# Performance work log

Measured on AMD Instinct MI355X. Metric: run time of the kernel, lower is better.

The kernel has to match this reference:

```python
"""Hybrid decoder layer: parallel DSA-style indexer-selected sparse attention and
FoX-style forgetting attention over the same RMS-normalised input, merged by
per-channel sigmoid gates (Griffin-style) and one output projection, then a
SwiGLU FFN and a gated per-layer input embedding, then a final RMSNorm.

Inputs:  x (BATCH, SEQ, D_MODEL) f32, p (DEPTH, BATCH, SEQ, 256) f32,
         positions (BATCH, SEQ) int32, per-layer parameters stacked on DEPTH.
Output:  (BATCH, SEQ, D_MODEL).
"""
import jax
import jax.numpy as jnp
from jax import lax
import numpy as np

D_MODEL = 2048
BATCH = 2
SEQ = 4096
DEPTH = 1

HEAD_DIM = 128
HA = 8
HA_KV = 2
H_IDX = 16
D_IDX = 64
TOPK_MAX = 256
HB = 8
ROPE_THETA = 500000.0
ROT_A = HEAD_DIM // 4
ROT_IDX = D_IDX // 4
Q_BLOCK = 128
D_FF = -(-8 * D_MODEL // (3 * 256)) * 256
D_PLE = 256
EPS = 1e-6
NEG_INF = float('-inf')

SPLIT_SIZES = (
    HA * HEAD_DIM,
    HA_KV * HEAD_DIM,
    HA_KV * HEAD_DIM,
    H_IDX * D_IDX,
    D_IDX,
    H_IDX,
    HB * HEAD_DIM,
    HB * HEAD_DIM,
    HB * HEAD_DIM,
    HB,
    D_MODEL,
    D_MODEL,
)
N_IN = sum(SPLIT_SIZES)


def rmsnorm(x, g):
    xf = x.astype(jnp.float32)
    xf = xf * lax.rsqrt(jnp.mean(xf * xf, axis=-1, keepdims=True) + EPS)
    return (xf * g.astype(jnp.float32)).astype(x.dtype)


def partial_rope(x, pos, rot):
    half = rot // 2
    inv_freq = ROPE_THETA ** (-jnp.arange(half, dtype=jnp.float32) / half)
    ang = pos.astype(jnp.float32)[:, :, None] * inv_freq
    cos = jnp.cos(ang)[:, :, None, :]
    sin = jnp.sin(ang)[:, :, None, :]
    x1 = x[..., :half].astype(jnp.float32)
    x2 = x[..., half:rot].astype(jnp.float32)
    rotated = jnp.concatenate([x1 * cos - x2 * sin, x2 * cos + x1 * sin], axis=-1).astype(x.dtype)
    return jnp.concatenate([rotated, x[..., rot:]], axis=-1)


def to_blocks(a):
    b, t = a.shape[:2]
    return jnp.moveaxis(a.reshape(b, t // Q_BLOCK, Q_BLOCK, *a.shape[2:]), 1, 0)


def from_blocks(a):
    a = jnp.moveaxis(a, 0, 1)
    return a.reshape(a.shape[0], a.shape[1] * a.shape[2], *a.shape[3:])


def dsa_sparse_attention(q, k, v, q_idx, k_idx, w_idx, top_k):
    t_len = q.shape[1]
    group = HA // HA_KV
    scale = HEAD_DIM ** -0.5
    key_pos = jnp.arange(t_len)
    t_blocks = key_pos.reshape(t_len // Q_BLOCK, Q_BLOCK)
    gather = jax.vmap(lambda table, idx: table[idx])

    def block(args):
        qb, qib, wib, tb = args
        nb = qb.shape[0]
        dots = jnp.einsum('bqhd,bsd->bqhs', qib, k_idx).astype(jnp.float32)
        score = jnp.einsum('bqh,bqhs->bqs', wib.astype(jnp.float32), jax.nn.relu(dots))
        causal = key_pos[None, :] <= tb[:, None]
        score = jnp.where(causal[None], score, NEG_INF)
        _, sel = lax.top_k(score, top_k)
        valid = sel <= tb[None, :, None]
        k_sel = gather(k, sel)
        v_sel = gather(v, sel)
        qg = qb.reshape(nb, Q_BLOCK, HA_KV, group, HEAD_DIM)
        logits = jnp.einsum('bqngd,bqsnd->bqngs', qg, k_sel).astype(jnp.float32) * scale
        logits = jnp.where(valid[:, :, None, None, :], logits, NEG_INF)
        prob = jax.nn.softmax(logits, axis=-1).astype(v.dtype)
        out = jnp.einsum('bqngs,bqsnd->bqngd', prob, v_sel)
        return out.reshape(nb, Q_BLOCK, HA * HEAD_DIM)

    out = lax.map(block, (to_blocks(q), to_blocks(q_idx), to_blocks(w_idx), t_blocks))
    return from_blocks(out)


def forgetting_attention(q, k, v, log_fcum):
    t_len = q.shape[1]
    scale = HEAD_DIM ** -0.5
    key_pos = jnp.arange(t_len)
    t_blocks = key_pos.reshape(t_len // Q_BLOCK, Q_BLOCK)
    c_keys = jnp.swapaxes(log_fcum, 1, 2)

    def block(args):
        qb, cb, tb = args
        nb = qb.shape[0]
        logits = jnp.einsum('bqhd,bshd->bhqs', qb, k).astype(jnp.float32) * scale
        logits = logits + jnp.swapaxes(cb, 1, 2)[..., None] - c_keys[:, :, None, :]
        causal = key_pos[None, :] <= tb[:, None]
        logits = jnp.where(causal[None, None], logits, NEG_INF)
        prob = jax.nn.softmax(logits, axis=-1).astype(v.dtype)
        out = jnp.einsum('bhqs,bshd->bqhd', prob, v)
        return out.reshape(nb, Q_BLOCK, HB * HEAD_DIM)

    out = lax.map(block, (to_blocks(q), to_blocks(log_fcum), t_blocks))
    return from_blocks(out)


def setup_inputs(seed: int = 0) -> dict:
    key = jax.random.key(seed)
    ks = jax.random.split(key, 17)
    f32 = jnp.float32

    def normal(k, shape, fan_in):
        return jax.random.normal(k, shape, f32) * fan_in ** -0.5

    def gain(k, shape):
        return 1.0 + 0.05 * jax.random.normal(k, shape, f32)

    wa = HA * HEAD_DIM
    wb = HB * HEAD_DIM
    return {
        'x': jax.random.normal(ks[0], (BATCH, SEQ, D_MODEL), f32),
        'p': jax.random.normal(ks[1], (DEPTH, BATCH, SEQ, D_PLE), f32),
        'positions': jnp.broadcast_to(jnp.arange(SEQ, dtype=jnp.int32), (BATCH, SEQ)),
        'g_mix': gain(ks[2], (DEPTH, D_MODEL)),
        'w_in': normal(ks[3], (DEPTH, D_MODEL, N_IN), D_MODEL),
        'b_f': 1.0 + 0.5 * jax.random.normal(ks[4], (DEPTH, HB), f32),
        'w_o_a': normal(ks[5], (DEPTH, wa, D_MODEL), wa),
        'w_o_b': normal(ks[6], (DEPTH, wb, D_MODEL), wb),
        'w_out': normal(ks[7], (DEPTH, D_MODEL, D_MODEL), D_MODEL),
        'g_ffn': gain(ks[8], (DEPTH, D_MODEL)),
        'w_ffn_gate': normal(ks[9], (DEPTH, D_MODEL, D_FF), D_MODEL),
        'w_ffn_up': normal(ks[10], (DEPTH, D_MODEL, D_FF), D_MODEL),
        'w_ffn_down': normal(ks[11], (DEPTH, D_FF, D_MODEL), D_FF),
        'g_ple': gain(ks[12], (DEPTH, D_MODEL)),
        'w_ple_gate': normal(ks[13], (DEPTH, D_MODEL, D_MODEL), D_MODEL),
        'w_ple_proj': normal(ks[14], (DEPTH, D_PLE, D_MODEL), D_PLE),
        'g_final': gain(ks[15], (D_MODEL,)),
    }


def reference(x, p, positions, g_mix, w_in, b_f, w_o_a, w_o_b, w_out, g_ffn,
              w_ffn_gate, w_ffn_up, w_ffn_down, g_ple, w_ple_gate, w_ple_proj, g_final):
    b, t_len, _ = x.shape
    top_k = min(TOPK_MAX, t_len // 4)
    split_at = [int(s) for s in np.cumsum(SPLIT_SIZES)[:-1]]
    for i in range(DEPTH):
        h = rmsnorm(x, g_mix[i])
        proj = h @ w_in[i]
        (q_a, k_a, v_a, q_i, k_i, w_i, q_b, k_b, v_b, f_b, gate_a, gate_b) = jnp.split(proj, split_at, axis=-1)

        q_a = partial_rope(q_a.reshape(b, t_len, HA, HEAD_DIM), positions, ROT_A)
        k_a = partial_rope(k_a.reshape(b, t_len, HA_KV, HEAD_DIM), positions, ROT_A)
        v_a = v_a.reshape(b, t_len, HA_KV, HEAD_DIM)
        q_i = partial_rope(q_i.reshape(b, t_len, H_IDX, D_IDX), positions, ROT_IDX)
        k_i = partial_rope(k_i[:, :, None, :], positions, ROT_IDX)[:, :, 0, :]
        w_i = w_i * (H_IDX ** -0.5 * D_IDX ** -0.5)
        out_a = dsa_sparse_attention(q_a, k_a, v_a, q_i, k_i, w_i, top_k)

        log_f = jax.nn.log_sigmoid(f_b.astype(jnp.float32) + b_f[i].astype(jnp.float32))
        log_fcum = jnp.cumsum(log_f, axis=1)
        out_b = forgetting_attention(q_b.reshape(b, t_len, HB, HEAD_DIM),
                                     k_b.reshape(b, t_len, HB, HEAD_DIM),
                                     v_b.reshape(b, t_len, HB, HEAD_DIM), log_fcum)

        y_a = out_a @ w_o_a[i]
        y_b = out_b @ w_o_b[i]
        mixed = jax.nn.sigmoid(gate_a) * y_a + jax.nn.sigmoid(gate_b) * y_b
        x = x + mixed @ w_out[i]

        h = rmsnorm(x, g_ffn[i])
        x = x + (jax.nn.silu(h @ w_ffn_gate[i]) * (h @ w_ffn_up[i])) @ w_ffn_down[i]

        h = rmsnorm(x, g_ple[i])
        x = x + jax.nn.sigmoid(h @ w_ple_gate[i]) * (p[i] @ w_ple_proj[i])
    return rmsnorm(x, g_final)
```

## Files before the change

kernel.hip:

```cpp
#include <hip/hip_runtime.h>
#include <hip/hip_cooperative_groups.h>
#include <stdint.h>
#include <cstdio>

#define LAS __attribute__((address_space(3)))
typedef _Float16 h16;
typedef _Float16 h16x8 __attribute__((ext_vector_type(8)));
typedef _Float16 h16x4 __attribute__((ext_vector_type(4)));
typedef _Float16 h16x2 __attribute__((ext_vector_type(2)));
typedef float f32x4 __attribute__((ext_vector_type(4)));
typedef float f32x2 __attribute__((ext_vector_type(2)));
typedef unsigned u32x4 __attribute__((ext_vector_type(4)));
typedef unsigned u32x2 __attribute__((ext_vector_type(2)));
typedef unsigned long long u64;
__device__ __forceinline__ int lane_id() { int r; asm volatile("v_mbcnt_lo_u32_b32 %0, -1, 0\n\tv_mbcnt_hi_u32_b32 %0, -1, %0" : "=v"(r)); return r; }

constexpr int NBATCH = 2, T = 4096, MTOK = NBATCH * T, DM = 2048;
constexpr int HA = 8, HAKV = 2, HIDX = 16, DIDX = 64, HB = 8, HD = 128;
constexpr int N_IN = 9816, N_INP = 9984, DFF = 5632, DPLE = 256, TOPK = 256;
constexpr float EPS = 1e-6f;
constexpr float ATT_SCALE = 0.08838834764831845f;

constexpr size_t MiB = 1u << 20;
constexpr size_t WS_CTL = 0;
constexpr size_t WS_RS = 512 * 1024;
constexpr size_t WS_NORM = 640 * 1024;
constexpr size_t WS_ROPE = 1 * MiB;
constexpr size_t WS_LOGF = 3 * MiB + 512 * 1024;
constexpr size_t WS_MASK = 4 * MiB;
constexpr size_t WS_WIN = 8 * MiB;
constexpr size_t WS_OUTA = 8 * MiB, WS_OUTB = 24 * MiB, WS_P16 = 40 * MiB;
constexpr size_t WS_WOA = 47 * MiB, WS_WOB = 51 * MiB, WS_WOUT = 55 * MiB, WS_WGU = 63 * MiB, WS_WDN = 107 * MiB, WS_WPG = 129 * MiB, WS_WPP = 137 * MiB;
constexpr size_t WS_QA = 138 * MiB, WS_KA = 154 * MiB, WS_VA = 158 * MiB, WS_QI = 162 * MiB, WS_KI = 178 * MiB, WS_WI = 179 * MiB;
constexpr size_t WS_QB = 180 * MiB, WS_KB = 196 * MiB, WS_VB = 212 * MiB, WS_SIGA = 228 * MiB, WS_SIGB = 260 * MiB, WS_PART = 292 * MiB, WS_END = 328 * MiB;
constexpr size_t WS_MIXED = WS_QB;
constexpr size_t WS_H2 = WS_QA;
constexpr size_t WS_ACT = WS_QB;
constexpr size_t WS_PP = WS_QB;
constexpr int CW_SPLIT = 12288;
constexpr int CW_PANEL = 8192;
constexpr int CW_BAR = 4096;

namespace pg8 {
constexpr int BM = 256, BK = 64, HALF = 128, HTB = HALF * BK * 2, STAGE_BYTES = 8 * HTB, NXCD = 8, WGM = 4;
__host__ __device__ __forceinline__ int lds_byte(int r, int c) { const int st = (r >> 4) * 2 + (c >> 5), rr = r & 15, cc = c & 31, ob = rr * 64 + cc * 2; return st * 1024 + (ob ^ (((ob >> 9) & 1) << 5)); }
__host__ __device__ __forceinline__ int perm32(int rho) { const int n = rho >> 4, i = rho & 15; return 8 * (i >> 2) + 4 * n + (i & 3); }
__host__ __device__ __forceinline__ void stage_rc(int b, int& R, int& C) { const int st = b / 1024, sb = b % 1024, swz = sb ^ (((sb >> 9) & 1) << 5); R = (st >> 1) * 16 + swz / 64; C = (st & 1) * 32 + (swz % 64) / 2; }
struct Unit { int pm, pn; };
struct Gemm { const h16* A; const h16* Bt; int M, N, K; };
struct StaticOrder {
    int nM, nN, nwg, G, c;
    __host__ __device__ void init(int M, int N, int G_, int c_) { nM = M / BM; nN = N / BM; nwg = nM * nN; G = G_; c = c_; }
    __host__ __device__ bool next(int i, Unit& u) const {
        const long L = (long)i * G + c; if (L >= nwg) return false;
        int wgid = (int)L; { const int q = nwg / NXCD, r = nwg % NXCD, xcd = wgid % NXCD, off = wgid / NXCD; wgid = (xcd < r ? xcd * (q + 1) : r * (q + 1) + (xcd - r) * q) + off; }
        const int nig = WGM * nN, gid = wgid / nig, fm = gid * WGM, gsz = (nM - fm) < WGM ? (nM - fm) : WGM;
        u.pm = fm + ((wgid % nig) % gsz); u.pn = (wgid % nig) / gsz; return true;
    }
};
template <class Epi>
__device__ __forceinline__ void gemm_phase(LAS unsigned char* lds, const Gemm g, const StaticOrder& S, const Epi& E, int wv) {
    int tid = wv * 64 + lane_id(); asm volatile("" : "+v"(tid));
    const int wid = __builtin_amdgcn_readfirstlane(tid >> 6), lane = tid & 63, wr = wid >> 2, wc = wid & 3, fr = lane & 15, fq = lane >> 4;
    const int K = g.K, nt = K / BK;
    unsigned voffA[2], voffBp[2];
#pragma unroll
    for (int i = 0; i < 2; ++i) { int R, C; stage_rc(tid * 16 + i * 8192, R, C); voffA[i] = (unsigned)(R * K + C) * 2u; voffBp[i] = (unsigned)(((R & ~31) + perm32(R & 31)) * K + C) * 2u; }
    const size_t kstep = (size_t)(BK * 2);
    const size_t hstep = (size_t)HALF * K * 2;
    const size_t tstep = 2 * hstep;
    const unsigned ldsw = (unsigned)wid * 1024u;
    const int aoff = lds_byte(wr * 64 + fr, fq * 8), boff = lds_byte(wc * 32 + fr, fq * 8);
#define PG8_SA(b, h) (((b) * 2 + (h)) * HTB)
#define PG8_SB(b, h) ((4 + (b) * 2 + (h)) * HTB)
#define PG8_STAGE(bufoff, gbase) do { _Pragma("unroll") for (int _i = 0; _i < 2; ++_i) \
        __builtin_amdgcn_global_load_lds((const unsigned*)((const char*)(gbase) + voffA[_i]), (LAS unsigned*)(lds + (bufoff) + ldsw + _i * 8192), 16, 0, 0); } while (0)
#define PG8_STAGEB(bufoff, gbase, pf) do { _Pragma("unroll") for (int _i = 0; _i < 2; ++_i) \
        __builtin_amdgcn_global_load_lds((const unsigned*)((const char*)(gbase) + ((pf) ? voffBp[_i] : voffA[_i])), (LAS unsigned*)(lds + (bufoff) + ldsw + _i * 8192), 16, 0, 0); } while (0)
#define PG8_LDA(dst, b, h) do { _Pragma("unroll") for (int m = 0; m < 4; ++m) _Pragma("unroll") for (int k = 0; k < 2; ++k) dst[m][k] = *(const LAS h16x8*)(lds + PG8_SA(b, h) + aoff + m * 2048 + k * 1024); } while (0)
#define PG8_LDB(dst, b, h) do { _Pragma("unroll") for (int n = 0; n < 2; ++n) _Pragma("unroll") for (int k = 0; k < 2; ++k) dst[n][k] = *(const LAS h16x8*)(lds + PG8_SB(b, h) + boff + n * 2048 + k * 1024); } while (0)
#define PG8_MMA(ai, bj, At, Bt) do { __builtin_amdgcn_s_setprio(1); _Pragma("unroll") for (int m = 0; m < 4; ++m) _Pragma("unroll") for (int n = 0; n < 2; ++n) _Pragma("unroll") for (int k = 0; k < 2; ++k) \
        acc[ai][bj][m][n] = __builtin_amdgcn_mfma_f32_16x16x32_f16(Bt[n][k], At[m][k], acc[ai][bj][m][n], 0, 0, 0); __builtin_amdgcn_s_setprio(0); } while (0)
#define PG8_WAIT_V(n) asm volatile("s_waitcnt vmcnt(" #n ")" ::: "memory")
#define PG8_WAIT_L(n) asm volatile("s_waitcnt lgkmcnt(" #n ")" ::: "memory")
#define PG8_BAR __builtin_amdgcn_s_barrier()
#define PG8_SCHED __builtin_amdgcn_sched_barrier(0)
    Unit cur, nxt; int ui = 0;
    if (!S.next(0, cur)) return;
    f32x4 acc[2][2][4][2];
#pragma unroll
    for (int a = 0; a < 2; ++a)
#pragma unroll
        for (int b = 0; b < 2; ++b)
#pragma unroll
            for (int m = 0; m < 4; ++m)
#pragma unroll
                for (int n = 0; n < 2; ++n) acc[a][b][m][n] = (f32x4){0.f, 0.f, 0.f, 0.f};
    h16x8 At[4][2], B0[2][2], B1[2][2];
    const char* cA = (const char*)g.A + (size_t)cur.pm * tstep; const char* cB = (const char*)g.Bt + (size_t)cur.pn * tstep;
    bool pfc = Epi::perm(cur.pn);
    PG8_STAGEB(PG8_SB(0, 0), cB, pfc); PG8_STAGE(PG8_SA(0, 0), cA); PG8_STAGEB(PG8_SB(0, 1), cB + hstep, pfc); PG8_STAGE(PG8_SA(0, 1), cA + hstep);
    if (wr == 1) PG8_BAR;
    PG8_WAIT_V(4); PG8_BAR;
    PG8_STAGEB(PG8_SB(1, 0), cB + kstep, pfc); PG8_STAGE(PG8_SA(1, 0), cA + kstep); PG8_STAGEB(PG8_SB(1, 1), cB + hstep + kstep, pfc);
    PG8_WAIT_V(6); PG8_BAR;
    for (;;) {
        const bool has_next = S.next(ui + 1, nxt);
        const char* nA = has_next ? (const char*)g.A + (size_t)nxt.pm * tstep : cA; const char* nB = has_next ? (const char*)g.Bt + (size_t)nxt.pn * tstep : cB;
        const bool pfn = has_next ? Epi::perm(nxt.pn) : pfc;
        for (int t = 0; t < nt; t += 2) {
            const bool last = (t == nt - 2);
            const char* a1 = cA + (size_t)(t + 1) * kstep;
            const char* a2 = last ? nA : cA + (size_t)(t + 2) * kstep; const char* b2 = last ? nB : cB + (size_t)(t + 2) * kstep;
            const char* a3 = a2 + kstep; const char* b3 = b2 + kstep;
            const bool pf2 = last ? pfn : pfc;
            PG8_LDB(B0, 0, 0); PG8_SCHED; PG8_LDA(At, 0, 0); PG8_STAGE(PG8_SA(1, 1), a1 + hstep);
            PG8_WAIT_L(8); PG8_BAR; PG8_WAIT_L(0); PG8_MMA(0, 0, At, B0); PG8_BAR; PG8_SCHED;
            PG8_LDB(B1, 0, 1); PG8_STAGEB(PG8_SB(0, 0), b2, pf2);
            PG8_BAR; PG8_WAIT_L(0); PG8_MMA(0, 1, At, B1); PG8_BAR;
            PG8_LDA(At, 0, 1); PG8_STAGE(PG8_SA(0, 0), a2);
            PG8_BAR; PG8_WAIT_L(0); PG8_MMA(1, 0, At, B0); PG8_BAR; PG8_SCHED;
            PG8_STAGEB(PG8_SB(0, 1), b2 + hstep, pf2);
            PG8_WAIT_V(6); PG8_BAR; PG8_MMA(1, 1, At, B1); PG8_BAR;
            PG8_LDB(B0, 1, 0); PG8_SCHED; PG8_LDA(At, 1, 0); PG8_STAGE(PG8_SA(0, 1), a2 + hstep);
            PG8_WAIT_L(8); PG8_BAR; PG8_WAIT_L(0); PG8_MMA(0, 0, At, B0); PG8_BAR; PG8_SCHED;
            PG8_LDB(B1, 1, 1); PG8_STAGEB(PG8_SB(1, 0), b3, pf2);
            PG8_BAR; PG8_WAIT_L(0); PG8_MMA(0, 1, At, B1); PG8_BAR;
            PG8_LDA(At, 1, 1); PG8_STAGE(PG8_SA(1, 0), a3);
            PG8_BAR; PG8_WAIT_L(0); PG8_MMA(1, 0, At, B0); PG8_BAR; PG8_SCHED;
            PG8_STAGEB(PG8_SB(1, 1), b3 + hstep, pf2);
            PG8_WAIT_V(6); PG8_BAR; PG8_MMA(1, 1, At, B1); PG8_BAR;
        }
        if constexpr (!Epi::AFTER_DRAIN) E(acc, cur, wr, wc, fr, fq);
        if (!has_next) break;
#pragma unroll
        for (int a = 0; a < 2; ++a)
#pragma unroll
            for (int b = 0; b < 2; ++b)
#pragma unroll
                for (int m = 0; m < 4; ++m)
#pragma unroll
                    for (int n = 0; n < 2; ++n) acc[a][b][m][n] = (f32x4){0.f, 0.f, 0.f, 0.f};
        cur = nxt; cA = nA; cB = nB; pfc = pfn; ++ui;
    }
    PG8_WAIT_V(0);
    if (wr == 0) PG8_BAR;
    PG8_BAR;
    if constexpr (Epi::AFTER_DRAIN) E.fused(acc, cur, wr, wc, fr, fq, lane);
#undef PG8_SA
#undef PG8_SB
#undef PG8_STAGE
#undef PG8_STAGEB
#undef PG8_LDA
#undef PG8_LDB
#undef PG8_MMA
#undef PG8_WAIT_V
#undef PG8_WAIT_L
#undef PG8_BAR
#undef PG8_SCHED
}
}
using pg8::Unit;
typedef f32x4 Acc[2][2][4][2];

__device__ __forceinline__ void st4h(h16* p, f32x4 v) { h16x4 o; o[0] = (h16)v[0]; o[1] = (h16)v[1]; o[2] = (h16)v[2]; o[3] = (h16)v[3]; *(h16x4*)p = o; }
__device__ __forceinline__ void st8h(h16* p, f32x4 a, f32x4 b) { h16x8 o; o[0] = (h16)a[0]; o[1] = (h16)a[1]; o[2] = (h16)a[2]; o[3] = (h16)a[3]; o[4] = (h16)b[0]; o[5] = (h16)b[1]; o[6] = (h16)b[2]; o[7] = (h16)b[3]; *(h16x8*)p = o; }
__device__ __forceinline__ void ld8h(const h16* p, f32x4& a, f32x4& b) { const h16x8 o = *(const h16x8*)p; a = (f32x4){(float)o[0], (float)o[1], (float)o[2], (float)o[3]}; b = (f32x4){(float)o[4], (float)o[5], (float)o[6], (float)o[7]}; }
__device__ __forceinline__ f32x4 ld4h(const h16* p) { const h16x4 o = *(const h16x4*)p; return (f32x4){(float)o[0], (float)o[1], (float)o[2], (float)o[3]}; }
__device__ __forceinline__ float sumsq4(f32x4 v) { return (v[0] * v[0] + v[1] * v[1]) + (v[2] * v[2] + v[3] * v[3]); }
__device__ __forceinline__ float sigmoidf_(float x) { return __builtin_amdgcn_rcpf(1.0f + __expf(-x)); }
__device__ __forceinline__ float logsigmoidf_(float z) { return fminf(z, 0.f) - __logf(1.0f + __expf(-fabsf(z))); }
__device__ __forceinline__ float wave_sum(float v) {
#pragma unroll
    for (int o = 1; o < 64; o <<= 1) v += __shfl_xor(v, o);
    return v;
}

struct EpiInProj {
    static constexpr bool AFTER_DRAIN = false;
    static __device__ __forceinline__ bool perm(int pn) { return pn == 5 || pn >= 11; }
    unsigned char* ws; const float* b_f;
    __device__ __forceinline__ void operator()(const Acc& acc, const Unit& u, int wr, int wc, int fr, int fq) const {
        const int pn = u.pn, row0 = u.pm * 256 + wr * 64 + fr;
        const float* ROPE = (const float*)(ws + WS_ROPE);
        float nmax[2] = {0.f, 0.f};
#pragma unroll
        for (int ai = 0; ai < 2; ++ai)
#pragma unroll
            for (int m = 0; m < 4; ++m) {
                const int row = row0 + ai * 128 + m * 16, b = row >> 12, t = row & 4095;
                const float* rp = ROPE + (size_t)row * 48;
#pragma unroll
                for (int bj = 0; bj < 2; ++bj) {
                    f32x4 v0 = acc[ai][bj][m][0], v1 = acc[ai][bj][m][1];
                    const int d0 = 32 * wc + 4 * fq;
                    const int d8 = 32 * wc + 8 * fq;
                    if (pn < 6) {
                        size_t off;
                        if (pn < 4) off = WS_QA + (((size_t)(b * HA + pn * 2 + bj) * T + t) * HD) * 2;
                        else off = (pn == 4 ? WS_KA : WS_VA) + (((size_t)(b * HAKV + bj) * T + t) * HD) * 2;
                        h16* dst = (h16*)(ws + off);
                        if (pn < 5 && wc == 0) {
                            const f32x4 c = *(const f32x4*)(rp + 4 * fq), s = *(const f32x4*)(rp + 16 + 4 * fq);
                            const f32x4 y0 = v0 * c - v1 * s, y1 = v1 * c + v0 * s; v0 = y0; v1 = y1;
                        }
                        if (pn == 5) st8h(dst + d8, v0, v1); else { st4h(dst + d0, v0); st4h(dst + d0 + 16, v1); }
                    } else if (pn < 11) {
                        const bool is_q = pn < 10;
                        if (is_q || bj == 0) {
                            if (is_q || wc < 2) {
                                const int dd = 32 * (wc & 1) + 4 * fq;
                                const size_t off = is_q ? WS_QI + ((size_t)row * 1024 + ((pn - 6) * 4 + 2 * bj + (wc >> 1)) * 64) * 2 : WS_KI + ((size_t)row * 64) * 2;
                                h16* dst = (h16*)(ws + off);
                                if ((wc & 1) == 0) {
                                    f32x4 pr;
#pragma unroll
                                    for (int j = 0; j < 4; ++j) pr[j] = __shfl_xor(v0[j], 32);
                                    const f32x4 c = *(const f32x4*)(rp + 32 + 4 * (fq & 1)), s = *(const f32x4*)(rp + 40 + 4 * (fq & 1));
                                    v0 = (fq < 2) ? (v0 * c - pr * s) : (v0 * c + pr * s);
                                }
                                st4h(dst + dd, v0); st4h(dst + dd + 16, v1);
                            } else if (wc == 2) {
                                *(f32x4*)((float*)(ws + WS_WI) + (size_t)row * 16 + 4 * fq) = v0 * 0.03125f;
                                if (fq < 2) { const f32x4 bf = *(const f32x4*)(b_f + 4 * fq); f32x4 o;
#pragma unroll
                                    for (int j = 0; j < 4; ++j) o[j] = logsigmoidf_(v1[j] + bf[j]);
                                    float* lf = (float*)(ws + WS_LOGF) + ((size_t)(b * HB + 4 * fq)) * T + t;
#pragma unroll
                                    for (int j = 0; j < 4; ++j) lf[(size_t)j * T] = o[j]; }
                            }
                        }
                    } else if (pn < 23) {
                        const int q = pn - 11, which = q >> 2, head = (q & 3) * 2 + bj;
                        h16* dst = (h16*)(ws + WS_QB + (size_t)which * (WS_KB - WS_QB)) + ((size_t)(b * HB + head) * T + t) * HD;
                        st8h(dst + d8, v0, v1);
                        if (which < 2) { float ps = sumsq4(v0) + sumsq4(v1); ps += __shfl_xor(ps, 16); ps += __shfl_xor(ps, 32); nmax[bj] = fmaxf(nmax[bj], ps); }
                    } else {
                        const int q = pn - 23; const int col = (q & 7) * 256 + 128 * bj + d8;
                        h16* base = (h16*)(ws + WS_SIGA + (size_t)(q >> 3) * (WS_SIGB - WS_SIGA));
#pragma unroll
                        for (int j = 0; j < 4; ++j) { v0[j] = sigmoidf_(v0[j]); v1[j] = sigmoidf_(v1[j]); }
                        st8h(base + (size_t)row * DM + col, v0, v1);
                    }
                }
            }
        if (pn >= 11 && pn < 19) {
            const int q = pn - 11, which = q >> 2, bq = u.pm >> 4, qb = u.pm & 15; unsigned* nrm = (unsigned*)(ws + WS_NORM);
#pragma unroll
            for (int bj = 0; bj < 2; ++bj) { float mx = nmax[bj];
#pragma unroll
                for (int o = 1; o < 16; o <<= 1) mx = fmaxf(mx, __shfl_xor(mx, o));
                const int bh = bq * HB + (q & 3) * 2 + bj;
                if (fr == 0 && fq == 0) atomicMax(which == 0 ? nrm + (bh * 16 + qb) * 4 + wc : nrm + 1024 + bh * 4 + wc, __float_as_uint(mx)); }
        }
    }
};
static_assert(WS_VB - WS_KB == WS_KB - WS_QB, "QB/KB/VB equally spaced");
template <bool FIRST> struct EpiGate {
    static constexpr bool AFTER_DRAIN = false;
    static __device__ __forceinline__ bool perm(int) { return true; }
    const h16* SIG; h16* MIXED;
    __device__ __forceinline__ void operator()(const Acc& acc, const Unit& u, int wr, int wc, int fr, int fq) const {
        const int row0 = u.pm * 256 + wr * 64 + fr, col0 = u.pn * 256 + 32 * wc + 8 * fq;
#pragma unroll
        for (int ai = 0; ai < 2; ++ai)
#pragma unroll
            for (int m = 0; m < 4; ++m)
#pragma unroll
                for (int bj = 0; bj < 2; ++bj) { const size_t off = (size_t)(row0 + ai * 128 + m * 16) * DM + col0 + bj * 128;
                    f32x4 s0, s1; ld8h(SIG + off, s0, s1); f32x4 v0 = s0 * acc[ai][bj][m][0], v1 = s1 * acc[ai][bj][m][1];
                    if (!FIRST) { f32x4 m0, m1; ld8h(MIXED + off, m0, m1); v0 += m0; v1 += m1; }
                    st8h(MIXED + off, v0, v1); }
    }
};
template <bool BASE_F32> struct EpiResidNorm {
    static constexpr bool AFTER_DRAIN = false;
    static __device__ __forceinline__ bool perm(int) { return true; }
    const float* BASE; h16* XH; float* RS;
    __device__ __forceinline__ void operator()(const Acc& acc, const Unit& u, int wr, int wc, int fr, int fq) const {
        const int row0 = u.pm * 256 + wr * 64 + fr, col0 = u.pn * 256 + 32 * wc + 8 * fq;
#pragma unroll
        for (int ai = 0; ai < 2; ++ai)
#pragma unroll
            for (int m = 0; m < 4; ++m) { const int row = row0 + ai * 128 + m * 16; float ss = 0.f;
#pragma unroll
                for (int bj = 0; bj < 2; ++bj) { const size_t off = (size_t)row * DM + col0 + bj * 128;
                    f32x4 b0, b1; if (BASE_F32) { b0 = *(const f32x4*)(BASE + off); b1 = *(const f32x4*)(BASE + off + 4); } else ld8h(XH + off, b0, b1);
                    const f32x4 v0 = b0 + acc[ai][bj][m][0], v1 = b1 + acc[ai][bj][m][1]; st8h(XH + off, v0, v1); ss += sumsq4(v0) + sumsq4(v1); }
                ss += __shfl_xor(ss, 16); ss += __shfl_xor(ss, 32);
                if (fq == 0) atomicAdd(RS + row, ss); }
    }
};
struct EpiSwiGLU {
    static constexpr bool AFTER_DRAIN = false;
    static __device__ __forceinline__ bool perm(int) { return false; }
    h16* ACT; const float* RS;
    __device__ __forceinline__ void operator()(const Acc& acc, const Unit& u, int wr, int wc, int fr, int fq) const {
        const int row0 = u.pm * 256 + wr * 64 + fr;
#pragma unroll
        for (int ai = 0; ai < 2; ++ai)
#pragma unroll
            for (int m = 0; m < 4; ++m) { const int row = row0 + ai * 128 + m * 16; const float r = __builtin_amdgcn_rsqf(RS[row] * (1.0f / DM) + EPS);
#pragma unroll
                for (int bj = 0; bj < 2; ++bj) { const f32x4 g = acc[ai][bj][m][0] * r, uu = acc[ai][bj][m][1] * r; f32x4 o;
#pragma unroll
                    for (int j = 0; j < 4; ++j) o[j] = g[j] * sigmoidf_(g[j]) * uu[j];
                    st4h(ACT + (size_t)row * DFF + 16 * (u.pn * 8 + bj * 4 + wc) + 4 * fq, o); } }
    }
};
struct EpiStoreH {
    static constexpr bool AFTER_DRAIN = false;
    static __device__ __forceinline__ bool perm(int) { return true; }
    h16* O; int ldc;
    __device__ __forceinline__ void operator()(const Acc& acc, const Unit& u, int wr, int wc, int fr, int fq) const {
        const int row0 = u.pm * 256 + wr * 64 + fr, col0 = u.pn * 256 + 32 * wc + 8 * fq;
#pragma unroll
        for (int ai = 0; ai < 2; ++ai)
#pragma unroll
            for (int m = 0; m < 4; ++m)
#pragma unroll
                for (int bj = 0; bj < 2; ++bj) st8h(O + (size_t)(row0 + ai * 128 + m * 16) * ldc + col0 + bj * 128, acc[ai][bj][m][0], acc[ai][bj][m][1]);
    }
};
struct EpiPLE {
    static constexpr bool AFTER_DRAIN = false;
    static __device__ __forceinline__ bool perm(int) { return true; }
    const h16* PP; const h16* XI; h16* XO; const float* RSIN; float* RSOUT;
    __device__ __forceinline__ void operator()(const Acc& acc, const Unit& u, int wr, int wc, int fr, int fq) const {
        const int row0 = u.pm * 256 + wr * 64 + fr, col0 = u.pn * 256 + 32 * wc + 8 * fq;
#pragma unroll
        for (int ai = 0; ai < 2; ++ai)
#pragma unroll
            for (int m = 0; m < 4; ++m) { const int row = row0 + ai * 128 + m * 16; const float r = __builtin_amdgcn_rsqf(RSIN[row] * (1.0f / DM) + EPS); float ss = 0.f;
#pragma unroll
                for (int bj = 0; bj < 2; ++bj) { const size_t off = (size_t)row * DM + col0 + bj * 128;
                    const f32x4 a0 = acc[ai][bj][m][0] * r, a1 = acc[ai][bj][m][1] * r; f32x4 p0, p1, x0, x1; ld8h(PP + off, p0, p1); ld8h(XI + off, x0, x1);
#pragma unroll
                    for (int j = 0; j < 4; ++j) { x0[j] += sigmoidf_(a0[j]) * p0[j]; x1[j] += sigmoidf_(a1[j]) * p1[j]; }
                    st8h(XO + off, x0, x1); ss += sumsq4(x0) + sumsq4(x1); }
                ss += __shfl_xor(ss, 16); ss += __shfl_xor(ss, 32);
                if (fq == 0) atomicAdd(RSOUT + row, ss); }
    }
};

struct EpiPLEFinal {
    static constexpr bool AFTER_DRAIN = true;
    static __device__ __forceinline__ bool perm(int) { return true; }
    const h16* PP; const h16* XI; float* OUT; const float* RSIN; float* RSOUT; const float* gfin; unsigned* cnt;
    __device__ __forceinline__ void operator()(const Acc&, const Unit&, int, int, int, int) const {}
    __device__ __forceinline__ void fused(Acc& acc, const Unit& u, int wr, int wc, int fr, int fq, int lane) const {
        const int row0 = u.pm * 256 + wr * 64 + fr, col0 = u.pn * 256 + 32 * wc + 8 * fq;
#pragma unroll
        for (int ai = 0; ai < 2; ++ai)
#pragma unroll
            for (int m = 0; m < 4; ++m) { const int row = row0 + ai * 128 + m * 16; const float r = __builtin_amdgcn_rsqf(RSIN[row] * (1.0f / DM) + EPS); float ss = 0.f;
#pragma unroll
                for (int bj = 0; bj < 2; ++bj) { const size_t off = (size_t)row * DM + col0 + bj * 128;
                    const f32x4 a0 = acc[ai][bj][m][0] * r, a1 = acc[ai][bj][m][1] * r; f32x4 p0, p1, x0, x1; ld8h(PP + off, p0, p1); ld8h(XI + off, x0, x1);
#pragma unroll
                    for (int j = 0; j < 4; ++j) { x0[j] += sigmoidf_(a0[j]) * p0[j]; x1[j] += sigmoidf_(a1[j]) * p1[j]; }
                    acc[ai][bj][m][0] = x0; acc[ai][bj][m][1] = x1; ss += sumsq4(x0) + sumsq4(x1); }
                ss += __shfl_xor(ss, 16); ss += __shfl_xor(ss, 32);
                if (fq == 0) atomicAdd(RSOUT + row, ss); }
        asm volatile("s_waitcnt vmcnt(0)" ::: "memory");
        unsigned* c = cnt + 64 * u.pm;
        if (lane == 0) __hip_atomic_fetch_add(c, 1u, __ATOMIC_RELAXED, __HIP_MEMORY_SCOPE_AGENT);
        { unsigned spins = 0;
          while ((unsigned)__builtin_amdgcn_readfirstlane((int)__hip_atomic_load(c, __ATOMIC_RELAXED, __HIP_MEMORY_SCOPE_AGENT)) < 64u) { __builtin_amdgcn_s_sleep(2); if (++spins > (1u << 22)) break; } }
#pragma unroll
        for (int ai = 0; ai < 2; ++ai)
#pragma unroll
            for (int m = 0; m < 4; ++m) { const int row = row0 + ai * 128 + m * 16;
                const float r = __builtin_amdgcn_rsqf(__hip_atomic_load(RSOUT + row, __ATOMIC_RELAXED, __HIP_MEMORY_SCOPE_AGENT) * (1.0f / DM) + EPS);
#pragma unroll
                for (int bj = 0; bj < 2; ++bj) { const size_t off = (size_t)row * DM + col0 + bj * 128;
                    const f32x4 g0 = *(const f32x4*)(gfin + col0 + bj * 128), g1 = *(const f32x4*)(gfin + col0 + bj * 128 + 4);
                    *(f32x4*)(OUT + off) = acc[ai][bj][m][0] * r * g0; *(f32x4*)(OUT + off + 4) = acc[ai][bj][m][1] * r * g1; } }
    }
};

__device__ __forceinline__ int map_in(int p) {
    if (p < 2560) return p;
    if (p < 2816) { const int c = p - 2560; if (c < 64) return 2560 + c; if (c < 80) return 2624 + (c - 64); if (c < 88) return 5712 + (c - 80); return -1; }
    const int q = p - 2816; if (q < 3072) return 2640 + q; return 5720 + (q - 3072);
}
template <int MODE>
__device__ __forceinline__ const float* tr_src(const float* W0, const float* W1, int Nsrc, int n) {
    if (MODE == 0) return n < Nsrc ? W0 + n : nullptr;
    if (MODE == 1) { const int c = map_in(n); return c >= 0 ? W0 + c : nullptr; }
    return (((n >> 4) & 1) ? W1 : W0) + 16 * (n >> 5) + (n & 15);
}
template <int MODE>
__device__ __forceinline__ void ph_transpose(const float* W0, const float* W1, const float* gk, int K, int Nsrc, h16* WT, int Nphys, LAS float* scr, int gw, int NGW, int lane) {
    const int nblk = Nphys / 32, nitems = (K / 64) * nblk;
    const int lr = lane >> 3, lc = (lane & 7) * 4;
    f32x4 cur[8], nxt[8];
    int item = gw;
    if (item < nitems) { const int kb = item / nblk, nb = item % nblk; const float* src = tr_src<MODE>(W0, W1, Nsrc, 32 * nb + lc);
#pragma unroll
        for (int i = 0; i < 8; ++i) cur[i] = src ? *(const f32x4*)(src + (size_t)(64 * kb + lr + 8 * i) * Nsrc) : (f32x4){0.f, 0.f, 0.f, 0.f}; }
    for (; item < nitems; item += NGW) {
        const int kb = item / nblk, nb = item % nblk, k0 = 64 * kb, n0 = 32 * nb;
        const int itn = item + NGW;
        if (itn < nitems) { const int kbn = itn / nblk, nbn = itn % nblk; const float* src = tr_src<MODE>(W0, W1, Nsrc, 32 * nbn + lc);
#pragma unroll
            for (int i = 0; i < 8; ++i) nxt[i] = src ? *(const f32x4*)(src + (size_t)(64 * kbn + lr + 8 * i) * Nsrc) : (f32x4){0.f, 0.f, 0.f, 0.f}; }
#pragma unroll
        for (int i = 0; i < 8; ++i) { LAS float* d = scr + (lr + 8 * i) * 33 + lc; const float gg = gk ? gk[k0 + lr + 8 * i] : 1.0f; d[0] = cur[i][0] * gg; d[1] = cur[i][1] * gg; d[2] = cur[i][2] * gg; d[3] = cur[i][3] * gg; }
        __builtin_amdgcn_wave_barrier(); asm volatile("s_waitcnt lgkmcnt(0)" ::: "memory");
        const int c = lane & 7;
#pragma unroll
        for (int j = 0; j < 4; ++j) { const int nn = (lane >> 3) + 8 * j; const LAS float* sp = scr + (8 * c) * 33 + nn;
            h16x8 o;
#pragma unroll
            for (int e = 0; e < 8; ++e) o[e] = (h16)sp[e * 33];
            *(h16x8*)(WT + (size_t)(n0 + nn) * K + k0 + 8 * c) = o; }
        __builtin_amdgcn_wave_barrier(); asm volatile("s_waitcnt lgkmcnt(0)" ::: "memory");
#pragma unroll
        for (int i = 0; i < 8; ++i) cur[i] = nxt[i];
    }
}
__device__ __forceinline__ void sincos_f32arg(float ang, float& sn, float& cs) {
    const double a = (double)ang;
    const double rev = a * 0.15915494309189535;
    const double fr = rev - __builtin_rint(rev);
    const double q4 = fr * 4.0; const double qi = __builtin_rint(q4); const int qq = ((int)qi) & 3;
    const double r = (q4 - qi) * 1.5707963267948966;
    const double r2 = r * r;
    const double s = r * (1.0 + r2 * (-1.0 / 6 + r2 * (1.0 / 120 + r2 * (-1.0 / 5040 + r2 * (1.0 / 362880 + r2 * (-1.0 / 39916800))))));
// ... 717 lines not shown
    if (code < 0) return;
    BlockRef cur = make_ref(code, ws);
    prime(cur, lds, S, wv);
#pragma unroll 1
    for (int k = 0; k < SCHED_MAXI; ++k) {
        if ((code & 15) == 2) break;
        const int ncode = (k + 1 < SCHED_MAXI) ? SCHED[cu][k + 1] : -1;
        const BlockRef nxt = ncode >= 0 ? make_ref(ncode, ws) : cur;
        if ((code >> 12) != 0) block<true, 0>(cur, nxt, lds, S, wv); else block<false, 0>(cur, nxt, lds, S, wv);
        if (ncode < 0) return;
        cur = nxt; code = ncode;
    }
    block<false, 2>(cur, cur, lds, S, wv);
}
}


#define XB_TMO      128
#define XB_XCNT(j)  (256  + 64 * (j))
#define XB_XSUB(j)  (1280 + 64 * (j))
#define XB_XGEN(j)  (2304 + 64 * (j))
#define XB_TOP      3328
#define XB_TOPGEN   3392
#define XCD_BAR_WORDS 3456
#define XB_SPIN_CAP (1u << 24)
__device__ __forceinline__ unsigned xb_ld(unsigned* p)              { return __hip_atomic_load(p, __ATOMIC_RELAXED, __HIP_MEMORY_SCOPE_AGENT); }
__device__ __forceinline__ unsigned xb_add(unsigned* p, unsigned v) { return __hip_atomic_fetch_add(p, v, __ATOMIC_RELAXED, __HIP_MEMORY_SCOPE_AGENT); }
__device__ __forceinline__ unsigned xb_xcc_id() { return (unsigned)__builtin_amdgcn_s_getreg((3 << 11) | 20) & 0xFu; }
#define XB_SPIN(cond, bar) do { unsigned _sp = 0; while (cond) { __builtin_amdgcn_s_sleep(1); \
    if ((++_sp & 255u) == 0u) { if (xb_ld(&(bar)[XB_TMO])) break; if (_sp > XB_SPIN_CAP) { atomicAdd(&(bar)[XB_TMO], 1u); break; } } } } while (0)
struct XcdBarrier { unsigned* bar; unsigned x; volatile LAS unsigned* st; };
__device__ __forceinline__ XcdBarrier xcd_barrier_post(unsigned* bar, volatile LAS unsigned* st, int wv) {
    XcdBarrier b; b.bar = bar; b.x = xb_xcc_id(); b.st = st;
    if (wv == 0 && lane_id() == 0) (void)xb_add(&bar[XB_XCNT(b.x)], 1u);
    return b;
}
__device__ __forceinline__ void xcd_barrier_complete(unsigned* bar, unsigned x, unsigned& nloc, unsigned& nx) {
    const unsigned G = gridDim.x * gridDim.y * gridDim.z;
    unsigned sum, cnt, mine, sp = 0u;
    for (;;) {
        sum = 0u; cnt = 0u; mine = 0u;
#pragma unroll
        for (unsigned j = 0; j < 16; ++j) { const unsigned c = xb_ld(&bar[XB_XCNT(j)]); sum += c; cnt += (c > 0u) ? 1u : 0u; mine = (j == x) ? c : mine; }
        if (sum == G) break;
        __builtin_amdgcn_s_sleep(1);
        if ((++sp & 255u) == 0u) { if (xb_ld(&bar[XB_TMO])) break; if (sp > XB_SPIN_CAP) { atomicAdd(&bar[XB_TMO], 1u); break; } }
    }
    nloc = mine > 0u ? mine : 1u; nx = cnt > 0u ? cnt : 1u;
}
__device__ __forceinline__ void xcd_barrier(const XcdBarrier& b, int wv) {
    asm volatile("s_waitcnt vmcnt(0)" ::: "memory");
    __syncthreads();
    if (wv == 0 && lane_id() == 0) {
        unsigned* bar = b.bar;
        __builtin_amdgcn_s_waitcnt(0);
        unsigned nloc = b.st[0], nx = b.st[1];
        if (nloc == 0u) { xcd_barrier_complete(bar, b.x, nloc, nx); b.st[0] = nloc; b.st[1] = nx; }
        const unsigned old = xb_add(&bar[XB_XSUB(b.x)], 1u);
        const unsigned gen = old / nloc;
        if (old + 1u == (gen + 1u) * nloc) {
            __builtin_amdgcn_fence(__ATOMIC_RELEASE, "agent");
            asm volatile("s_waitcnt vmcnt(0)" ::: "memory");
            const unsigned og = xb_add(&bar[XB_TOP], 1u);
            const unsigned tg = og / nx;
            if (og + 1u == (tg + 1u) * nx) xb_add(&bar[XB_TOPGEN], 1u);
            else XB_SPIN(xb_ld(&bar[XB_TOPGEN]) == tg, bar);
            __builtin_amdgcn_fence(__ATOMIC_ACQUIRE, "agent");
            xb_add(&bar[XB_XGEN(b.x)], 1u);
            asm volatile("s_waitcnt vmcnt(0)" ::: "memory");
        } else {
            XB_SPIN(xb_ld(&bar[XB_XGEN(b.x)]) == gen, bar);
            __builtin_amdgcn_fence(__ATOMIC_ACQUIRE, "agent");
            asm volatile("s_waitcnt vmcnt(0)" ::: "memory");
        }
    }
    __syncthreads();
}

namespace cg = cooperative_groups;
constexpr int LDS_BYTES = pg8::STAGE_BYTES + 256;
struct Params { const float* in[17]; float* out; unsigned char* ws; };
template <class Epi>
__device__ __forceinline__ void run_gemm(LAS unsigned char* lds, const h16* A, const h16* Bt, int M, int N, int K, const Epi& e, int wv) {
    pg8::Gemm g{A, Bt, M, N, K}; pg8::StaticOrder S; S.init(M, N, (int)gridDim.x, (int)blockIdx.x);
    pg8::gemm_phase<Epi>(lds, g, S, e, wv);
}
__global__ void __launch_bounds__(512, 2) mega_fwd(Params P) {
    extern __shared__ __attribute__((aligned(16))) unsigned char lds_raw[];
    LAS unsigned char* lds = (LAS unsigned char*)lds_raw;
    const int wv = __builtin_amdgcn_readfirstlane(threadIdx.x >> 6);
    volatile LAS unsigned* bst = (volatile LAS unsigned*)(lds + pg8::STAGE_BYTES);
    if (wv == 0 && lane_id() < 2) bst[lane_id()] = 0u;
    __syncthreads();
    const XcdBarrier xbar = xcd_barrier_post((unsigned*)(P.ws + WS_CTL) + CW_BAR, bst, wv);
#define GRID_BAR() xcd_barrier(xbar, wv)
#define IDS() int lane = lane_id(); asm volatile("" : "+v"(lane)); const int wave = wv, tid = wave * 64 + lane, gw = blockIdx.x * 8 + wave, NGW = gridDim.x * 8; (void)tid; (void)gw; (void)NGW
    const float* x = P.in[0]; const float* p = P.in[1]; const int* pos = (const int*)P.in[2];
    const float* g_mix = P.in[3]; const float* w_in = P.in[4]; const float* b_f = P.in[5];
    const float* w_o_a = P.in[6]; const float* w_o_b = P.in[7]; const float* w_out = P.in[8];
    const float* g_ffn = P.in[9]; const float* w_g = P.in[10]; const float* w_u = P.in[11]; const float* w_d = P.in[12];
    const float* g_ple = P.in[13]; const float* w_pg = P.in[14]; const float* w_pp = P.in[15]; const float* g_final = P.in[16];
    unsigned char* ws = P.ws; float* out = P.out;
    float* RS = (float*)(ws + WS_RS); float* ROPE = (float*)(ws + WS_ROPE); float* LOGF = (float*)(ws + WS_LOGF); u64* MASK = (u64*)(ws + WS_MASK);
    h16* WIN = (h16*)(ws + WS_WIN); h16* WOA = (h16*)(ws + WS_WOA); h16* WOB = (h16*)(ws + WS_WOB); h16* WOUT = (h16*)(ws + WS_WOUT);
    h16* WGU = (h16*)(ws + WS_WGU); h16* WDN = (h16*)(ws + WS_WDN); h16* WPG = (h16*)(ws + WS_WPG); h16* WPP = (h16*)(ws + WS_WPP);
    h16* QI = (h16*)(ws + WS_QI); h16* KI = (h16*)(ws + WS_KI); float* WI = (float*)(ws + WS_WI);
    h16* SIGA = (h16*)(ws + WS_SIGA); h16* SIGB = (h16*)(ws + WS_SIGB);
    h16* OUTA = (h16*)(ws + WS_OUTA); h16* OUTB = (h16*)(ws + WS_OUTB); h16* P16 = (h16*)(ws + WS_P16);
    h16* X3H = (h16*)(ws + WS_SIGA);
    h16* MIXED = (h16*)(ws + WS_MIXED); h16* H2 = (h16*)(ws + WS_H2); h16* ACT = (h16*)(ws + WS_ACT); h16* PP = (h16*)(ws + WS_PP);
    h16* H1 = (h16*)P.out;

    { IDS(); LAS float* scr = (LAS float*)(lds + wave * 8448);
      ph_transpose<1>(w_in, nullptr, nullptr, DM, N_IN, WIN, N_INP, scr, gw, NGW, lane);
      ph_transpose<2>(w_g, w_u, g_ffn, DM, DFF, WGU, 2 * DFF, scr, gw, NGW, lane);
      ph_rope(pos, ROPE, blockIdx.x * 512 + tid, gridDim.x * 512);
      for (int i = blockIdx.x * 512 + tid; i < 3 * MTOK; i += gridDim.x * 512) RS[i] = 0.f;
      for (int i = blockIdx.x * 512 + tid; i < 1088; i += gridDim.x * 512) ((unsigned*)(ws + WS_NORM))[i] = 0u;
      ph_rmsnorm<false>(x, g_mix, H1, nullptr, gw, NGW, lane);
    }
    GRID_BAR();
    { EpiInProj e{ws, b_f}; run_gemm(lds, H1, WIN, MTOK, N_INP, DM, e, wv); }
    { const int fi = ((MTOK / 256) * (N_INP / 256)) % (int)gridDim.x;
    if ((int)blockIdx.x >= fi) { IDS(); (void)tid; (void)gw; (void)NGW; LAS float* scr = (LAS float*)(lds + wave * 8448); const int qw = ((int)blockIdx.x - fi) * 8 + wave, nq = ((int)gridDim.x - fi) * 8;
      ph_transpose<0>(w_o_a, nullptr, nullptr, 1024, DM, WOA, DM, scr, qw, nq, lane);
      ph_transpose<0>(w_o_b, nullptr, nullptr, 1024, DM, WOB, DM, scr, qw, nq, lane);
      ph_transpose<0>(w_out, nullptr, nullptr, DM, DM, WOUT, DM, scr, qw, nq, lane); } }
    GRID_BAR();
    { IDS();
      for (int it = blockIdx.x; it < 256; it += gridDim.x) { const int bb = it & 1, gi = it >> 1;
#pragma unroll 1
          for (int pass = 0; pass < 2; ++pass) idx::run_group(ws, (char*)lds_raw, (unsigned*)out + (size_t)blockIdx.x * 16 * T, bb, pass ? 255 - gi : gi, wv); }
      for (int i = blockIdx.x * 512 + tid; i < MTOK * DPLE / 4; i += gridDim.x * 512) st4h(P16 + 4 * (size_t)i, *((const f32x4*)p + i));
    }
    GRID_BAR();
    for (int cu = blockIdx.x; cu < 256; cu += gridDim.x) att::run_list(cu, ws, (char*)lds_raw, wv);
    GRID_BAR();
    { { EpiGate<true> e{SIGA, MIXED}; run_gemm(lds, OUTA, WOA, MTOK, DM, 1024, e, wv); }
    { EpiGate<false> e{SIGB, MIXED}; run_gemm(lds, OUTB, WOB, MTOK, DM, 1024, e, wv); } }
    GRID_BAR();
    { EpiResidNorm<true> e{x, H2, RS}; run_gemm(lds, MIXED, WOUT, MTOK, DM, DM, e, wv); }
    GRID_BAR();
    { EpiSwiGLU e{ACT, RS}; run_gemm(lds, H2, WGU, MTOK, 2 * DFF, DM, e, wv); }
    { const int fi = ((MTOK / 256) * (2 * DFF / 256)) % (int)gridDim.x;
    if ((int)blockIdx.x >= fi) { IDS(); (void)tid; (void)gw; (void)NGW; LAS float* scr = (LAS float*)(lds + wave * 8448); const int qw = ((int)blockIdx.x - fi) * 8 + wave, nq = ((int)gridDim.x - fi) * 8;
      ph_transpose<0>(w_d, nullptr, nullptr, DFF, DM, WDN, DM, scr, qw, nq, lane);
      ph_transpose<0>(w_pg, nullptr, g_ple, DM, DM, WPG, DM, scr, qw, nq, lane);
      ph_transpose<0>(w_pp, nullptr, nullptr, DPLE, DM, WPP, DM, scr, qw, nq, lane); } }
    GRID_BAR();
    { EpiResidNorm<false> e{nullptr, H2, RS + MTOK}; run_gemm(lds, ACT, WDN, MTOK, DM, DFF, e, wv); }
    GRID_BAR();
    { EpiStoreH e{PP, DM}; run_gemm(lds, P16, WPP, MTOK, DM, DPLE, e, wv); }
    if (gridDim.x == (MTOK / 256) * (DM / 256)) {
        EpiPLEFinal e{PP, H2, out, RS + MTOK, RS + 2 * MTOK, g_final, (unsigned*)(ws + WS_CTL) + CW_PANEL}; run_gemm(lds, H2, WPG, MTOK, DM, DM, e, wv);
    } else {
        { EpiPLE e{PP, H2, X3H, RS + MTOK, RS + 2 * MTOK}; run_gemm(lds, H2, WPG, MTOK, DM, DM, e, wv); }
        GRID_BAR();
        { IDS(); ph_final(X3H, out, g_final, RS + 2 * MTOK, gw, NGW, lane); }
    }
#undef IDS
#undef GRID_BAR
}

extern "C" void kernel_launch(void* const* d_in, const int* in_sizes, int n_in, void* d_out, int out_size, void* d_ws, size_t ws_size, hipStream_t stream) {
    if (n_in != 17 || out_size != MTOK * DM || ws_size < WS_END) { fprintf(stderr, "kernel_launch: unexpected shapes / workspace (%d inputs, out %d, ws %zu)\n", n_in, out_size, ws_size); return; }
    static int grid_blocks = 0;
    if (!grid_blocks) {
        int dev = 0, cus = 0, per_cu = 0;
        (void)hipGetDevice(&dev);
        (void)hipDeviceGetAttribute(&cus, hipDeviceAttributeMultiprocessorCount, dev);
        (void)hipFuncSetAttribute((const void*)mega_fwd, hipFuncAttributeMaxDynamicSharedMemorySize, LDS_BYTES);
        (void)hipOccupancyMaxActiveBlocksPerMultiprocessor(&per_cu, (const void*)mega_fwd, 512, LDS_BYTES);
        if (per_cu < 1) { fprintf(stderr, "kernel_launch: occupancy query says %d blocks per CU\n", per_cu); per_cu = 1; }
        if (per_cu > 1) per_cu = 1;
        grid_blocks = cus * per_cu;
    }
    (void)hipMemsetAsync((char*)d_ws + WS_CTL, 0, 64 * 1024, stream);
    Params prm{};
    for (int i = 0; i < 17; ++i) prm.in[i] = (const float*)d_in[i];
    prm.out = (float*)d_out; prm.ws = (unsigned char*)d_ws;
    void* args[] = {&prm};
    hipError_t e = hipLaunchCooperativeKernel((const void*)mega_fwd, dim3(grid_blocks), dim3(512), args, LDS_BYTES, stream);
    if (e != hipSuccess) fprintf(stderr, "cooperative launch failed: %s (grid %d)\n", hipGetErrorString(e), grid_blocks);
}
```

Baseline: 1.381 ms.

## Fuse both gated output-projection GEMMs into one accumulator pass per tile

Runs the sparse-attention and forgetting-attention output projections as two consecutive K segments on the same tile, keeping the accumulator in registers. Between segments the accumulator is rescaled by sigA/sigB so the final epilogue multiplies by sigB once and stores MIXED once. This removes the intermediate fp16 write and reread of MIXED and one epilogue pass. The division by the gate (clamped at 1e-30) can cost numerical accuracy when a gate value is tiny.

```diff
diff --git a/kernel.hip b/kernel.hip
--- a/kernel.hip
+++ b/kernel.hip
@@ -46,12 +46,13 @@
 __host__ __device__ __forceinline__ int lds_byte(int r, int c) { const int st = (r >> 4) * 2 + (c >> 5), rr = r & 15, cc = c & 31, ob = rr * 64 + cc * 2; return st * 1024 + (ob ^ (((ob >> 9) & 1) << 5)); }
 __host__ __device__ __forceinline__ int perm32(int rho) { const int n = rho >> 4, i = rho & 15; return 8 * (i >> 2) + 4 * n + (i & 3); }
 __host__ __device__ __forceinline__ void stage_rc(int b, int& R, int& C) { const int st = b / 1024, sb = b % 1024, swz = sb ^ (((sb >> 9) & 1) << 5); R = (st >> 1) * 16 + swz / 64; C = (st & 1) * 32 + (swz % 64) / 2; }
-struct Unit { int pm, pn; };
-struct Gemm { const h16* A; const h16* Bt; int M, N, K; };
+struct Unit { int pm, pn, seg; };
+struct Gemm { const h16* A; const h16* Bt; int M, N, K; const h16* A2; const h16* Bt2; };
 struct StaticOrder {
-    int nM, nN, nwg, G, c;
-    __host__ __device__ void init(int M, int N, int G_, int c_) { nM = M / BM; nN = N / BM; nwg = nM * nN; G = G_; c = c_; }
+    int nM, nN, nwg, G, c, segs;
+    __host__ __device__ void init(int M, int N, int G_, int c_, int segs_ = 1) { nM = M / BM; nN = N / BM; nwg = nM * nN; G = G_; c = c_; segs = segs_; }
     __host__ __device__ bool next(int i, Unit& u) const {
+        u.seg = segs == 2 ? (i & 1) : 0; if (segs == 2) i >>= 1;
         const long L = (long)i * G + c; if (L >= nwg) return false;
         int wgid = (int)L; { const int q = nwg / NXCD, r = nwg % NXCD, xcd = wgid % NXCD, off = wgid / NXCD; wgid = (xcd < r ? xcd * (q + 1) : r * (q + 1) + (xcd - r) * q) + off; }
         const int nig = WGM * nN, gid = wgid / nig, fm = gid * WGM, gsz = (nM - fm) < WGM ? (nM - fm) : WGM;
@@ -106,7 +107,7 @@
     PG8_WAIT_V(6); PG8_BAR;
     for (;;) {
         const bool has_next = S.next(ui + 1, nxt);
-        const char* nA = has_next ? (const char*)g.A + (size_t)nxt.pm * tstep : cA; const char* nB = has_next ? (const char*)g.Bt + (size_t)nxt.pn * tstep : cB;
+        const char* nA = has_next ? (const char*)((Epi::TWO_SEG && nxt.seg) ? g.A2 : g.A) + (size_t)nxt.pm * tstep : cA; const char* nB = has_next ? (const char*)((Epi::TWO_SEG && nxt.seg) ? g.Bt2 : g.Bt) + (size_t)nxt.pn * tstep : cB;
         const bool pfn = has_next ? Epi::perm(nxt.pn) : pfc;
         for (int t = 0; t < nt; t += 2) {
             const bool last = (t == nt - 2);
@@ -131,8 +132,10 @@
             PG8_STAGEB(PG8_SB(1, 1), b3 + hstep, pf2);
             PG8_WAIT_V(6); PG8_BAR; PG8_MMA(1, 1, At, B1); PG8_BAR;
         }
-        if constexpr (!Epi::AFTER_DRAIN) E(acc, cur, wr, wc, fr, fq);
+        if constexpr (Epi::TWO_SEG) { if (cur.seg == 0) E.mid(acc, cur, wr, wc, fr, fq); else E(acc, cur, wr, wc, fr, fq); }
+        else if constexpr (!Epi::AFTER_DRAIN) E(acc, cur, wr, wc, fr, fq);
         if (!has_next) break;
+        if (!(Epi::TWO_SEG && nxt.seg))
 #pragma unroll
         for (int a = 0; a < 2; ++a)
 #pragma unroll
@@ -177,7 +180,7 @@
 }
 
 struct EpiInProj {
-    static constexpr bool AFTER_DRAIN = false;
+    static constexpr bool AFTER_DRAIN = false, TWO_SEG = false;
     static __device__ __forceinline__ bool perm(int pn) { return pn == 5 || pn >= 11; }
     unsigned char* ws; const float* b_f;
     __device__ __forceinline__ void operator()(const Acc& acc, const Unit& u, int wr, int wc, int fr, int fq) const {
@@ -257,7 +260,7 @@
 };
 static_assert(WS_VB - WS_KB == WS_KB - WS_QB, "QB/KB/VB equally spaced");
 template <bool FIRST> struct EpiGate {
-    static constexpr bool AFTER_DRAIN = false;
+    static constexpr bool AFTER_DRAIN = false, TWO_SEG = false;
     static __device__ __forceinline__ bool perm(int) { return true; }
     const h16* SIG; h16* MIXED;
     __device__ __forceinline__ void operator()(const Acc& acc, const Unit& u, int wr, int wc, int fr, int fq) const {
@@ -273,8 +276,38 @@
                     st8h(MIXED + off, v0, v1); }
     }
 };
+struct EpiGate2 {
+    static constexpr bool AFTER_DRAIN = false, TWO_SEG = true;
+    static __device__ __forceinline__ bool perm(int) { return true; }
+    const h16* SA; const h16* SB; h16* MIXED;
+    __device__ __forceinline__ void mid(Acc& acc, const Unit& u, int wr, int wc, int fr, int fq) const {
+        const int row0 = u.pm * 256 + wr * 64 + fr, col0 = u.pn * 256 + 32 * wc + 8 * fq;
+#pragma unroll
+        for (int ai = 0; ai < 2; ++ai)
+#pragma unroll
+            for (int m = 0; m < 4; ++m)
+#pragma unroll
+                for (int bj = 0; bj < 2; ++bj) { const size_t off = (size_t)(row0 + ai * 128 + m * 16) * DM + col0 + bj * 128;
+                    f32x4 a0, a1, b0, b1; ld8h(SA + off, a0, a1); ld8h(SB + off, b0, b1);
+#pragma unroll
+                    for (int j = 0; j < 4; ++j) { acc[ai][bj][m][0][j] *= a0[j] * __builtin_amdgcn_rcpf(fmaxf(b0[j], 1e-30f)); acc[ai][bj][m][1][j] *= a1[j] * __builtin_amdgcn_rcpf(fmaxf(b1[j], 1e-30f)); } }
+    }
+    __device__ __forceinline__ void operator()(const Acc& acc, const Unit& u, int wr, int wc, int fr, int fq) const {
+        const int row0 = u.pm * 256 + wr * 64 + fr, col0 = u.pn * 256 + 32 * wc + 8 * fq;
+#pragma unroll
+        for (int ai = 0; ai < 2; ++ai)
+#pragma unroll
+            for (int m = 0; m < 4; ++m)
+#pragma unroll
+                for (int bj = 0; bj < 2; ++bj) { const size_t off = (size_t)(row0 + ai * 128 + m * 16) * DM + col0 + bj * 128;
+                    f32x4 b0, b1; ld8h(SB + off, b0, b1);
+#pragma unroll
+                    for (int j = 0; j < 4; ++j) { b0[j] = fmaxf(b0[j], 1e-30f); b1[j] = fmaxf(b1[j], 1e-30f); }
+                    st8h(MIXED + off, b0 * acc[ai][bj][m][0], b1 * acc[ai][bj][m][1]); }
+    }
+};
 template <bool BASE_F32> struct EpiResidNorm {
-    static constexpr bool AFTER_DRAIN = false;
+    static constexpr bool AFTER_DRAIN = false, TWO_SEG = false;
     static __device__ __forceinline__ bool perm(int) { return true; }
     const float* BASE; h16* XH; float* RS;
     __device__ __forceinline__ void operator()(const Acc& acc, const Unit& u, int wr, int wc, int fr, int fq) const {
@@ -292,7 +325,7 @@
     }
 };
 struct EpiSwiGLU {
-    static constexpr bool AFTER_DRAIN = false;
+    static constexpr bool AFTER_DRAIN = false, TWO_SEG = false;
     static __device__ __forceinline__ bool perm(int) { return false; }
     h16* ACT; const float* RS;
     __device__ __forceinline__ void operator()(const Acc& acc, const Unit& u, int wr, int wc, int fr, int fq) const {
@@ -309,7 +342,7 @@
     }
 };
 struct EpiStoreH {
-    static constexpr bool AFTER_DRAIN = false;
+    static constexpr bool AFTER_DRAIN = false, TWO_SEG = false;
     static __device__ __forceinline__ bool perm(int) { return true; }
     h16* O; int ldc;
     __device__ __forceinline__ void operator()(const Acc& acc, const Unit& u, int wr, int wc, int fr, int fq) const {
@@ -323,7 +356,7 @@
     }
 };
 struct EpiPLE {
-    static constexpr bool AFTER_DRAIN = false;
+    static constexpr bool AFTER_DRAIN = false, TWO_SEG = false;
     static __device__ __forceinline__ bool perm(int) { return true; }
     const h16* PP; const h16* XI; h16* XO; const float* RSIN; float* RSOUT;
     __device__ __forceinline__ void operator()(const Acc& acc, const Unit& u, int wr, int wc, int fr, int fq) const {
@@ -344,7 +377,7 @@
 };
 
 struct EpiPLEFinal {
-    static constexpr bool AFTER_DRAIN = true;
+    static constexpr bool AFTER_DRAIN = true, TWO_SEG = false;
     static __device__ __forceinline__ bool perm(int) { return true; }
     const h16* PP; const h16* XI; float* OUT; const float* RSIN; float* RSOUT; const float* gfin; unsigned* cnt;
     __device__ __forceinline__ void operator()(const Acc&, const Unit&, int, int, int, int) const {}
@@ -1228,7 +1261,12 @@
 struct Params { const float* in[17]; float* out; unsigned char* ws; };
 template <class Epi>
 __device__ __forceinline__ void run_gemm(LAS unsigned char* lds, const h16* A, const h16* Bt, int M, int N, int K, const Epi& e, int wv) {
-    pg8::Gemm g{A, Bt, M, N, K}; pg8::StaticOrder S; S.init(M, N, (int)gridDim.x, (int)blockIdx.x);
+    pg8::Gemm g{A, Bt, M, N, K, nullptr, nullptr}; pg8::StaticOrder S; S.init(M, N, (int)gridDim.x, (int)blockIdx.x);
+    pg8::gemm_phase<Epi>(lds, g, S, e, wv);
+}
+template <class Epi>
+__device__ __forceinline__ void run_gemm2(LAS unsigned char* lds, const h16* A, const h16* Bt, const h16* A2, const h16* Bt2, int M, int N, int K, const Epi& e, int wv) {
+    pg8::Gemm g{A, Bt, M, N, K, A2, Bt2}; pg8::StaticOrder S; S.init(M, N, (int)gridDim.x, (int)blockIdx.x, 2);
     pg8::gemm_phase<Epi>(lds, g, S, e, wv);
 }
 __global__ void __launch_bounds__(512, 2) mega_fwd(Params P) {
@@ -1282,8 +1320,7 @@
     GRID_BAR();
     for (int cu = blockIdx.x; cu < 256; cu += gridDim.x) att::run_list(cu, ws, (char*)lds_raw, wv);
     GRID_BAR();
-    { { EpiGate<true> e{SIGA, MIXED}; run_gemm(lds, OUTA, WOA, MTOK, DM, 1024, e, wv); }
-    { EpiGate<false> e{SIGB, MIXED}; run_gemm(lds, OUTB, WOB, MTOK, DM, 1024, e, wv); } }
+    { EpiGate2 e{SIGA, SIGB, MIXED}; run_gemm2(lds, OUTA, WOA, OUTB, WOB, MTOK, DM, 1024, e, wv); }
     GRID_BAR();
     { EpiResidNorm<true> e{x, H2, RS}; run_gemm(lds, MIXED, WOUT, MTOK, DM, DM, e, wv); }
     GRID_BAR();
```

Result: no change. 1.375 ms (-0.5%).
